# Optimization experiments

Hardware: AMD Instinct MI355X
Metric: run time of the kernel (lower is better)

Reference implementation:

```python
import math
import jax, jax.numpy as jnp
from jax import lax

D_MODEL = 1024
BATCH = 1
SEQ = 16384
DEPTH = 1
DEC_BATCH = 32
DEC_SEQ = 32
PAST_LEN = 1024

CHUNK = 64
Q_BLOCK = 128
SSM_WIDTH = D_MODEL // 2
SSM_GROUP = 16
SSM_GROUPS = SSM_WIDTH // SSM_GROUP
SSM_STATE = 64
DT_MIN = 1e-3
DT_MAX = 1e-1
MLA_HEADS = 4
QK_NOPE = 128
QK_ROPE = 64
V_HEAD = 128
MLA_WIDTH = MLA_HEADS * V_HEAD
Q_LORA = 384
KV_LORA = 256
ROPE_THETA = 10000.0
MLA_SCALE = (QK_NOPE + QK_ROPE) ** -0.5
IN_WIDTH = SSM_WIDTH + Q_LORA + KV_LORA + QK_ROPE
MIX_WIDTH = SSM_WIDTH + MLA_WIDTH
N_MEM = 256
X_HEADS = 4
X_HEAD_DIM = D_MODEL // X_HEADS
D_FF = 4 * D_MODEL
ALPHA = (2 * DEPTH) ** 0.25
BETA = (8 * DEPTH) ** -0.25
EPS = 1e-5
NEG_INF = -1e30


def _layer_norm(x, g, b):
    xf = x.astype(jnp.float32)
    mu = jnp.mean(xf, -1, keepdims=True)
    var = jnp.mean(jnp.square(xf - mu), -1, keepdims=True)
    return ((xf - mu) * lax.rsqrt(var + EPS) * g.astype(jnp.float32) + b.astype(jnp.float32)).astype(x.dtype)


def _rms_norm(x, g):
    xf = x.astype(jnp.float32)
    return (xf * lax.rsqrt(jnp.mean(xf * xf, -1, keepdims=True) + EPS) * g.astype(jnp.float32)).astype(x.dtype)


def _rope(x, pos):
    half = QK_ROPE // 2
    inv = ROPE_THETA ** (-jnp.arange(half, dtype=jnp.float32) / half)
    ang = pos.astype(jnp.float32)[:, None] * inv[None, :]
    cos = jnp.cos(ang)[None, :, None, :]
    sin = jnp.sin(ang)[None, :, None, :]
    xf = x.astype(jnp.float32)
    x1, x2 = xf[..., :half], xf[..., half:]
    return jnp.concatenate([x1 * cos - x2 * sin, x2 * cos + x1 * sin], -1).astype(x.dtype)


def _chunk_attend(q, k, v, q_pos, k_pos):
    s = jnp.einsum('bqhd,bkhd->bhqk', q, k).astype(jnp.float32) * MLA_SCALE
    mask = (k_pos // CHUNK)[None, :] <= (q_pos // CHUNK)[:, None]
    s = jnp.where(mask[None, None], s, NEG_INF)
    p = jax.nn.softmax(s, axis=-1).astype(v.dtype)
    return jnp.einsum('bhqk,bkhd->bqhd', p, v)


def _blocked_attend(q, k, v, q_pos, k_pos):
    b, s, hh, dk = q.shape
    nblk = s // Q_BLOCK
    qb = jnp.moveaxis(q.reshape(b, nblk, Q_BLOCK, hh, dk), 1, 0)
    pb = q_pos.reshape(nblk, Q_BLOCK)
    ob = lax.map(lambda qp: _chunk_attend(qp[0], k, v, qp[1], k_pos), (qb, pb))
    return jnp.moveaxis(ob, 0, 1).reshape(b, s, hh, v.shape[-1])


def _s5_scan(u, h0_re, h0_im, a_re, a_im, b_re, b_im, c_re, c_im, d_skip, log_dt):
    nb, s = u.shape[:2]
    f32 = jnp.float32
    ug = u.astype(f32).reshape(nb, s, SSM_GROUPS, SSM_GROUP)
    ar, ai = a_re.astype(f32), a_im.astype(f32)
    dt = jnp.exp(log_dt.astype(f32))[:, None]
    mag = jnp.exp(ar * dt)
    lb_re, lb_im = mag * jnp.cos(ai * dt), mag * jnp.sin(ai * dt)
    nr, ni = lb_re - 1.0, lb_im
    den = ar * ar + ai * ai
    f_re, f_im = (nr * ar + ni * ai) / den, (ni * ar - nr * ai) / den
    br, bi = b_re.astype(f32), b_im.astype(f32)
    bb_re = f_re[..., None] * br - f_im[..., None] * bi
    bb_im = f_re[..., None] * bi + f_im[..., None] * br
    bu_re = jnp.einsum('gph,bsgh->bsgp', bb_re, ug)
    bu_im = jnp.einsum('gph,bsgh->bsgp', bb_im, ug)
    h0r, h0i = h0_re.astype(f32), h0_im.astype(f32)
    bu_re = bu_re.at[:, 0].add(lb_re * h0r - lb_im * h0i)
    bu_im = bu_im.at[:, 0].add(lb_re * h0i + lb_im * h0r)
    a_seq_re = jnp.broadcast_to(lb_re, bu_re.shape)
    a_seq_im = jnp.broadcast_to(lb_im, bu_im.shape)

    def combine(e1, e2):
        a1r, a1i, b1r, b1i = e1
        a2r, a2i, b2r, b2i = e2
        return (a1r * a2r - a1i * a2i, a1r * a2i + a1i * a2r,
                a2r * b1r - a2i * b1i + b2r, a2r * b1i + a2i * b1r + b2i)

    _, _, xr, xi = lax.associative_scan(combine, (a_seq_re, a_seq_im, bu_re, bu_im), axis=1)
    y = (jnp.einsum('ghp,bsgp->bsgh', c_re.astype(f32), xr)
         - jnp.einsum('ghp,bsgp->bsgh', c_im.astype(f32), xi)
         + d_skip.astype(f32) * ug)
    return y.reshape(nb, s, SSM_WIDTH).astype(u.dtype), xr[:, -1], xi[:, -1]


def _token_mixer(h, pos, past_ckv, past_kpe, ssm0_re, ssm0_im, block_sweep,
                 w_in, g_q, w_q_up, g_kv, w_kv_up, a_re, a_im, b_re, b_im, c_re, c_im,
                 d_skip, log_dt, w_glu, g_out_ssm, g_out_mla, w_o):
    nb, s = h.shape[:2]
    proj = jnp.einsum('bsd,de->bse', h, w_in)
    u, c_q, c_kv, k_pe = jnp.split(
        proj, [SSM_WIDTH, SSM_WIDTH + Q_LORA, SSM_WIDTH + Q_LORA + KV_LORA], axis=-1)
    y_ssm, ssm_re, ssm_im = _s5_scan(u, ssm0_re, ssm0_im, a_re, a_im, b_re, b_im,
                                     c_re, c_im, d_skip, log_dt)
    g = jnp.einsum('bsc,ce->bse', jax.nn.gelu(y_ssm), w_glu)
    o_ssm = g[..., :SSM_WIDTH] * jax.nn.sigmoid(g[..., SSM_WIDTH:])
    q = jnp.einsum('bsr,rhe->bshe', _rms_norm(c_q, g_q), w_q_up)
    q = jnp.concatenate([q[..., :QK_NOPE], _rope(q[..., QK_NOPE:], pos)], -1)
    ckv_new = _rms_norm(c_kv, g_kv)
    kpe_new = _rope(k_pe[:, :, None, :], pos)[:, :, 0, :]
    if past_ckv is None:
        ckv_all, kpe_all, k_pos = ckv_new, kpe_new, pos
    else:
        past_len = past_ckv.shape[1]
        ckv_all = jnp.concatenate([past_ckv.astype(ckv_new.dtype), ckv_new], 1)
        kpe_all = jnp.concatenate([past_kpe.astype(kpe_new.dtype), kpe_new], 1)
        k_pos = jnp.concatenate([jnp.arange(past_len, dtype=jnp.int32), pos])
    kv = jnp.einsum('bsr,rhe->bshe', ckv_all, w_kv_up)
    k = jnp.concatenate(
        [kv[..., :QK_NOPE], jnp.broadcast_to(kpe_all[:, :, None, :], kv.shape[:3] + (QK_ROPE,))], -1)
    v = kv[..., QK_NOPE:]
    if block_sweep:
        attn = _blocked_attend(q, k, v, pos, k_pos)
    else:
        attn = _chunk_attend(q, k, v, pos, k_pos)
    o_mla = attn.reshape(nb, s, MLA_WIDTH)
    mixed = jnp.concatenate([_rms_norm(o_ssm, g_out_ssm), _rms_norm(o_mla, g_out_mla)], -1)
    return jnp.einsum('bsc,cd->bsd', mixed, w_o), ckv_new, kpe_new, ssm_re, ssm_im


def _mem_kv(mem, w_xk, w_xv):
    return (jnp.einsum('bmd,dhe->bmhe', mem, w_xk), jnp.einsum('bmd,dhe->bmhe', mem, w_xv))


def _mem_attend(h, mem_k, mem_v, w_xq, w_xo):
    q = jnp.einsum('bsd,dhe->bshe', h, w_xq)
    s = jnp.einsum('bshe,bmhe->bhsm', q, mem_k.astype(q.dtype)).astype(jnp.float32) * (X_HEAD_DIM ** -0.5)
    p = jax.nn.softmax(s, axis=-1).astype(q.dtype)
    o = jnp.einsum('bhsm,bmhe->bshe', p, mem_v.astype(q.dtype))
    return jnp.einsum('bshe,hed->bsd', o, w_xo)


def _sq_relu_mlp(h, w_ff1, w_ff2):
    z = jax.nn.relu(jnp.einsum('bsd,df->bsf', h, w_ff1))
    return jnp.einsum('bsf,fd->bsd', z * z, w_ff2)


def _layer(h, pos, past_ckv, past_kpe, ssm0_re, ssm0_im, mem_k, mem_v, block_sweep,
           w_in, g_q, w_q_up, g_kv, w_kv_up, a_re, a_im, b_re, b_im, c_re, c_im, d_skip,
           log_dt, w_glu, g_out_ssm, g_out_mla, w_o, w_xq, w_xo, w_ff1, w_ff2, ln_g, ln_b):
    a, ckv, kpe, sr, si = _token_mixer(
        h, pos, past_ckv, past_kpe, ssm0_re, ssm0_im, block_sweep,
        w_in, g_q, w_q_up, g_kv, w_kv_up, a_re, a_im, b_re, b_im, c_re, c_im,
        d_skip, log_dt, w_glu, g_out_ssm, g_out_mla, w_o)
    h = _layer_norm(ALPHA * h + a, ln_g[0], ln_b[0])
    h = _layer_norm(ALPHA * h + _mem_attend(h, mem_k, mem_v, w_xq, w_xo), ln_g[1], ln_b[1])
    h = _layer_norm(ALPHA * h + _sq_relu_mlp(h, w_ff1, w_ff2), ln_g[2], ln_b[2])
    return h, ckv, kpe, sr, si


def setup_inputs(seed: int = 0) -> dict:
    key = jax.random.key(seed)
    ks = iter(jax.random.split(key, 40))
    f32 = jnp.float32

    def nrm(shape, scale):
        return jax.random.normal(next(ks), shape, f32) * scale

    L, G, P, H = DEPTH, SSM_GROUPS, SSM_STATE, SSM_GROUP
    n = jnp.arange(P, dtype=f32)
    log_dt = math.log(DT_MIN) + jax.random.uniform(next(ks), (L, G), f32) * (math.log(DT_MAX) - math.log(DT_MIN))
    return {
        "x_prompt": nrm((BATCH, SEQ, D_MODEL), 1.0),
        "x_sample": nrm((DEC_BATCH, DEC_SEQ, D_MODEL), 1.0),
        "mem_prompt": nrm((BATCH, N_MEM, D_MODEL), 1.0),
        "cache_mla_ckv": nrm((L, DEC_BATCH, PAST_LEN, KV_LORA), 1.0),
        "cache_mla_kpe": nrm((L, DEC_BATCH, PAST_LEN, QK_ROPE), 1.0),
        "state_ssm_re": nrm((L, DEC_BATCH, G, P), 0.1),
        "state_ssm_im": nrm((L, DEC_BATCH, G, P), 0.1),
        "cache_mem_k": nrm((L, DEC_BATCH, N_MEM, X_HEADS, X_HEAD_DIM), 1.0),
        "cache_mem_v": nrm((L, DEC_BATCH, N_MEM, X_HEADS, X_HEAD_DIM), 1.0),
        "w_in": nrm((L, D_MODEL, IN_WIDTH), D_MODEL ** -0.5),
        "g_q": 1.0 + nrm((L, Q_LORA), 0.01),
        "w_q_up": nrm((L, Q_LORA, MLA_HEADS, QK_NOPE + QK_ROPE), Q_LORA ** -0.5),
        "g_kv": 1.0 + nrm((L, KV_LORA), 0.01),
        "w_kv_up": nrm((L, KV_LORA, MLA_HEADS, QK_NOPE + V_HEAD), KV_LORA ** -0.5),
        "a_re": -0.5 + nrm((L, G, P), 0.01),
        "a_im": math.pi * n + nrm((L, G, P), 0.01),
        "b_re": nrm((L, G, P, H), (2 * H) ** -0.5),
        "b_im": nrm((L, G, P, H), (2 * H) ** -0.5),
        "c_re": nrm((L, G, H, P), (2 * P) ** -0.5),
        "c_im": nrm((L, G, H, P), (2 * P) ** -0.5),
        "d_skip": nrm((L, G, H), 1.0),
        "log_dt": log_dt,
        "w_glu": nrm((L, SSM_WIDTH, 2 * SSM_WIDTH), SSM_WIDTH ** -0.5),
        "g_out_ssm": 1.0 + nrm((L, SSM_WIDTH), 0.01),
        "g_out_mla": 1.0 + nrm((L, MLA_WIDTH), 0.01),
        "w_o": nrm((L, MIX_WIDTH, D_MODEL), MIX_WIDTH ** -0.5 * BETA),
        "w_xq": nrm((L, D_MODEL, X_HEADS, X_HEAD_DIM), D_MODEL ** -0.5),
        "w_xk": nrm((L, D_MODEL, X_HEADS, X_HEAD_DIM), D_MODEL ** -0.5),
        "w_xv": nrm((L, D_MODEL, X_HEADS, X_HEAD_DIM), D_MODEL ** -0.5),
        "w_xo": nrm((L, X_HEADS, X_HEAD_DIM, D_MODEL), D_MODEL ** -0.5 * BETA),
        "w_ff1": nrm((L, D_MODEL, D_FF), D_MODEL ** -0.5),
        "w_ff2": nrm((L, D_FF, D_MODEL), D_FF ** -0.5 * BETA),
        "ln_g": 1.0 + nrm((L, 3, D_MODEL), 0.01),
        "ln_b": nrm((L, 3, D_MODEL), 0.01),
    }


def reference(x_prompt, x_sample, mem_prompt, cache_mla_ckv, cache_mla_kpe, state_ssm_re,
              state_ssm_im, cache_mem_k, cache_mem_v, w_in, g_q, w_q_up, g_kv, w_kv_up,
              a_re, a_im, b_re, b_im, c_re, c_im, d_skip, log_dt, w_glu, g_out_ssm,
# ... rest of the reference not shown
```

## Files before the change

### kernel.hip

```cpp
#include <hip/hip_runtime.h>
#include <hip/hip_cooperative_groups.h>
#include <cstdio>
#include <cstdint>
namespace cg = cooperative_groups;

#ifndef N_LAUNCH_MODE
#define N_LAUNCH_MODE 1
#endif

#define LAS __attribute__((address_space(3)))
#define PG8_LAS LAS
typedef unsigned short bf16_t;
typedef short bf16x8 __attribute__((ext_vector_type(8)));
typedef float f32x4 __attribute__((ext_vector_type(4)));
typedef float f32x16 __attribute__((ext_vector_type(16)));
typedef unsigned u32x4 __attribute__((ext_vector_type(4)));
typedef unsigned u32x2 __attribute__((ext_vector_type(2)));

constexpr int TP = 16384, TS = 1024, MTOK = TP + TS;
constexpr int DM = 1024, NPAST = 1024, KVS = 1056;
constexpr int KVROWS = TP + 32 * KVS;
constexpr int KVPAD = KVROWS + 64;
constexpr float EPSN = 1e-5f;
constexpr float ALPHA = 1.189207115002721f;
constexpr float LOG2E = 1.4426950408889634f;
constexpr float QSCALE = 0.07216878364870322f * LOG2E;
constexpr float XSCALE = 0.0625f * LOG2E;

constexpr size_t O_Y = 0, O_CKVP = 17825792, O_KPEP = 22020096, O_SREP = 23068672, O_SIMP = 23070720, O_MKP = 23072768,
                 O_MVP = 23334912, O_CKVS = 23597056, O_KPES = 23859200, O_SRES = 23924736, O_SIMS = 23990272;

constexpr size_t MiB = 1u << 20;
constexpr size_t al256(size_t x) { return (x + 255) & ~(size_t)255; }
constexpr size_t W_WIN = 0;
constexpr size_t W_WQ = W_WIN + al256(1280 * 1024 * 2);
constexpr size_t W_WK = W_WQ + al256(768 * 384 * 2);
constexpr size_t W_WV = W_WK + al256(512 * 256 * 2);
constexpr size_t W_WGLU = W_WV + al256(512 * 256 * 2);
constexpr size_t W_WO = W_WGLU + al256(1024 * 512 * 2);
constexpr size_t W_WXQ = W_WO + 2 * MiB;
constexpr size_t W_WXK = W_WXQ + 2 * MiB;
constexpr size_t W_WXV = W_WXK + 2 * MiB;
constexpr size_t W_WXO = W_WXV + 2 * MiB;
constexpr size_t W_WFF1 = W_WXO + 2 * MiB;
constexpr size_t W_WFF2 = W_WFF1 + 8 * MiB;
constexpr size_t W_CSXQ = W_WFF2 + 8 * MiB;
constexpr size_t W_BWXQ = W_CSXQ + 4096;
constexpr size_t W_CSFF1 = W_BWXQ + 4096;
constexpr size_t W_BWFF1 = W_CSFF1 + 16384;
constexpr size_t W_LAM = W_BWFF1 + 16384;
constexpr size_t W_LAM64 = W_LAM + 16384;
constexpr size_t W_BB = W_LAM64 + 16384;
constexpr size_t W_MEMB = W_BB + 2 * 32 * 64 * 16 * 4;
constexpr size_t W_XK0 = W_MEMB + 256 * 1024 * 2;
constexpr size_t W_XVT0 = W_XK0 + 256 * 1024 * 2;
constexpr size_t W_STSSM = W_XVT0 + 256 * 1024 * 2;
constexpr size_t W_STMLA = W_STSSM + al256(16 * MTOK * 4);
constexpr size_t W_ST1 = W_STMLA + al256(4 * MTOK * 4);
constexpr size_t W_ST2 = W_ST1 + al256(32 * MTOK * 4);
constexpr size_t W_SEND = W_ST2 + al256(32 * MTOK * 4);
constexpr size_t W_BAR = W_SEND + 256 * 2 * 2048 * 4;
constexpr size_t BAR_BYTES = 16384;
constexpr size_t W_ACT = (W_BAR + BAR_BYTES + MiB - 1) / MiB * MiB;
constexpr size_t A_KN = W_ACT, A_VT = W_ACT + 50 * MiB, A_Q = W_ACT + 100 * MiB, A_KPE = W_ACT + 126 * MiB, A_CKV = W_ACT + 133 * MiB,
                 A_CQN = W_ACT + 158 * MiB, A_MIX = W_ACT + 171 * MiB, A_PQ = W_ACT, A_XB = W_ACT + 51 * MiB, A_R1B = W_ACT,
                 A_XQ = W_ACT + 34 * MiB, A_XKS = W_ACT + 68 * MiB, A_XVTS = W_ACT + 84 * MiB, A_XO = W_ACT + 101 * MiB,
                 A_R2B = W_ACT + 140 * MiB, A_Z = W_ACT, WS_END = W_ACT + 205 * MiB;
static_assert(WS_END <= 256 * MiB, "workspace");
static_assert((size_t)KVPAD * 512 * 2 <= 50 * MiB && (size_t)MTOK * 768 * 2 <= 26 * MiB && (size_t)KVPAD * 64 * 2 <= 7 * MiB && (size_t)KVPAD * 256 * 2 <= 25 * MiB &&
              (size_t)MTOK * 384 * 2 <= 13 * MiB && (size_t)MTOK * 1024 * 2 <= 34 * MiB && (size_t)MTOK * 768 * 4 <= 51 * MiB && (size_t)MTOK * 4096 * 2 <= 136 * MiB, "regions");

constexpr int LDS_BYTES = 141312 + 64;

__constant__ double c_invrev[32] = {0.15915494309189535,0.11934937021124886,0.089499401608891013,0.067115083005227255,0.050329212104487035,0.037741584717419771,0.028302195830623399,0.02122365276477766,0.015915494309189534,0.011934937021124886,0.0089499401608891024,0.0067115083005227253,0.0050329212104487037,0.0037741584717419772,0.0028302195830623399,0.0021223652764777662,0.0015915494309189536,0.0011934937021124885,0.00089499401608891024,0.0006711508300522726,0.00050329212104487033,0.00037741584717419774,0.00028302195830623395,0.00021223652764777661,0.00015915494309189535,0.00011934937021124886,8.9499401608891018e-05,6.7115083005227254e-05,5.0329212104487035e-05,3.7741584717419777e-05,2.8302195830623396e-05,2.1223652764777659e-05};

__device__ __forceinline__ unsigned cvt_pk_bf16(float lo, float hi) { unsigned r; asm volatile("v_cvt_pk_bf16_f32 %0, %1, %2" : "=v"(r) : "v"(lo), "v"(hi)); return r; }
__device__ __forceinline__ u32x2 pack4(f32x4 v) { u32x2 w; w.x = cvt_pk_bf16(v[0], v[1]); w.y = cvt_pk_bf16(v[2], v[3]); return w; }
__device__ __forceinline__ float bf16_round(float x) { return __uint_as_float(cvt_pk_bf16(x, 0.f) << 16); }
__device__ __forceinline__ void rope_cs(int pos, int i, float& c, float& s) {
    double rev = (double)pos * c_invrev[i]; rev -= __builtin_floor(rev); const float r = (float)rev;
    s = __builtin_amdgcn_sinf(r); c = __builtin_amdgcn_cosf(r);
}
__device__ __forceinline__ int tok_pos(int row) { return row < TP ? row : NPAST + ((row - TP) & 31); }
__device__ __forceinline__ int swap23(int r) { return (r & ~12) | ((r & 4) << 1) | ((r & 8) >> 1); }
__device__ __forceinline__ int tok_kvrow(int row) { return row < TP ? row : TP + ((row - TP) >> 5) * KVS + NPAST + ((row - TP) & 31); }

struct Args { const float* in[34]; float* out; unsigned char* ws; int ph_lo, ph_hi; };
struct Frame {
    const Args* a; float* out; unsigned char* ws; LAS unsigned char* lds;
    int tid, lane, wid, G, bid;
};

namespace pg8 {
constexpr int BM = 256, BK = 64, HALF = 128, HTB = HALF * BK * 2, STAGE_BYTES = 8 * HTB, NXCD = 8, WGM = 8;
__host__ __device__ __forceinline__ int lds_byte(int r, int c) { const int st = (r >> 4) * 2 + (c >> 5), rr = r & 15, cc = c & 31, ob = rr * 64 + cc * 2; return st * 1024 + (ob ^ (((ob >> 9) & 1) << 5)); }
__host__ __device__ __forceinline__ void stage_rc(int b, int& R, int& C) { const int st = b / 1024, sb = b % 1024, swz = sb ^ (((sb >> 9) & 1) << 5); R = (st >> 1) * 16 + swz / 64; C = (st & 1) * 32 + (swz % 64) / 2; }
__host__ __device__ __forceinline__ int perm32(int rho) { const int n = rho >> 4, i = rho & 15; return 8 * (i >> 2) + 4 * n + (i & 3); }
struct Unit { int pm, pn, idx, ko; };
struct Gemm { const bf16_t* A; const bf16_t* Bt; int M, N, K, LD; };
struct StaticOrder {
    int nM, nN, nwg, G, c;
    __device__ __forceinline__ void init(int M, int N, int G_, int c_, int rot) { nM = M / BM; nN = N / BM; nwg = nM * nN; G = G_; c = (c_ + rot) % G_; }
    __device__ __forceinline__ bool next(int i, Unit& u) const {
        const long L = (long)i * G + c; if (L >= nwg) return false;
        int wgid = (int)L; { const int q = nwg / NXCD, r = nwg % NXCD, xcd = wgid % NXCD, off = wgid / NXCD; wgid = (xcd < r ? xcd * (q + 1) : r * (q + 1) + (xcd - r) * q) + off; }
        const int nig = WGM * nN, gid = wgid / nig, fm = gid * WGM, gsz = (nM - fm) < WGM ? (nM - fm) : WGM;
        u.pm = fm + ((wgid % nig) % gsz); u.pn = (wgid % nig) / gsz; u.idx = i; u.ko = 0; return true;
    }
    __device__ __forceinline__ void a_ready(const Unit&) const {}
    __device__ __forceinline__ void done(const Unit&) const {}
};
struct SplitKOrder {
    int nt, nN, ns, ks, G, c;
    __device__ __forceinline__ bool next(int i, Unit& u) const { const int L = i * G + c; if (L >= nt * ns) return false; const int t = L % nt, s = L / nt; u.pm = t / nN; u.pn = t % nN; u.idx = i; u.ko = s * ks; return true; }
    __device__ __forceinline__ void a_ready(const Unit&) const {}
    __device__ __forceinline__ void done(const Unit&) const {}
};
template <class Epi, class Sched, bool ALIGN_EPI = false, bool SP2 = false>
__device__ __forceinline__ void gemm_phase(PG8_LAS unsigned char* lds, const Gemm g, const Sched& S, const Epi& E) {
    const int tid = threadIdx.x, wid = __builtin_amdgcn_readfirstlane(tid >> 6), lane = tid & 63, wr = wid >> 2, wc = wid & 3, fr = lane & 15, fq = lane >> 4;
    int K_ = g.K; asm volatile("" : "+s"(K_)); const int K = K_, nt = K / BK, LD = g.LD ? g.LD : K;
    unsigned voffA[2], voffB[2];
#pragma unroll
    for (int i = 0; i < 2; ++i) { int R, C; stage_rc(tid * 16 + i * 8192, R, C); const int Rb = Epi::PERM ? ((R & ~31) + perm32(R & 31)) : R;
        voffA[i] = (unsigned)(R * LD + C) * 2u; voffB[i] = (unsigned)(Rb * LD + C) * 2u; }
    const size_t kstep = (size_t)(BK * 2);
    const size_t hstep = (size_t)HALF * LD * 2;
    const size_t tstep = 2 * hstep;
    const unsigned ldsw = (unsigned)wid * 1024u;
    const int aoff = lds_byte(wr * 64 + fr, fq * 8), boff = lds_byte(wc * 32 + fr, fq * 8);
#define PG8_SA(b, h) (((b) * 2 + (h)) * HTB)
#define PG8_SB(b, h) ((4 + (b) * 2 + (h)) * HTB)
#define PG8_STAGE(bufoff, gbase, voff) do { _Pragma("unroll") for (int _i = 0; _i < 2; ++_i) \
        __builtin_amdgcn_global_load_lds((const unsigned*)((const char*)(gbase) + (voff)[_i]), (PG8_LAS unsigned*)(lds + (bufoff) + ldsw + _i * 8192), 16, 0, 0); } while (0)
#define PG8_LDA(dst, b, h) do { _Pragma("unroll") for (int m = 0; m < 4; ++m) _Pragma("unroll") for (int k = 0; k < 2; ++k) dst[m][k] = *(const PG8_LAS bf16x8*)(lds + PG8_SA(b, h) + aoff + m * 2048 + k * 1024); } while (0)
#define PG8_LDB(dst, b, h) do { _Pragma("unroll") for (int n = 0; n < 2; ++n) _Pragma("unroll") for (int k = 0; k < 2; ++k) dst[n][k] = *(const PG8_LAS bf16x8*)(lds + PG8_SB(b, h) + boff + n * 2048 + k * 1024); } while (0)
#define PG8_MMA(ai, bj, At, Bt) do { __builtin_amdgcn_s_setprio(1); _Pragma("unroll") for (int m = 0; m < 4; ++m) _Pragma("unroll") for (int n = 0; n < 2; ++n) _Pragma("unroll") for (int k = 0; k < 2; ++k) \
        acc[ai][bj][m][n] = __builtin_amdgcn_mfma_f32_16x16x32_bf16(Bt[n][k], At[m][k], acc[ai][bj][m][n], 0, 0, 0); __builtin_amdgcn_s_setprio(0); } while (0)
#define PG8_WAIT_V(n) asm volatile("s_waitcnt vmcnt(" #n ")" ::: "memory")
#define PG8_WAIT_L(n) asm volatile("s_waitcnt lgkmcnt(" #n ")" ::: "memory")
#define PG8_BAR __builtin_amdgcn_s_barrier()
#define PG8_SCHED __builtin_amdgcn_sched_barrier(0)
    Unit cur, nxt; int ui = 0;
    if (!S.next(0, cur)) return;
    f32x4 acc[2][2][4][2];
#pragma unroll
    for (int a = 0; a < 2; ++a)
#pragma unroll
        for (int b = 0; b < 2; ++b)
#pragma unroll
            for (int m = 0; m < 4; ++m)
#pragma unroll
                for (int n = 0; n < 2; ++n) acc[a][b][m][n] = (f32x4){0.f, 0.f, 0.f, 0.f};
    bf16x8 At[4][2], B0[2][2], B1[2][2];
    const char* cA = (const char*)g.A + (size_t)cur.pm * tstep + (size_t)cur.ko * 2; const char* cB = (const char*)g.Bt + (size_t)cur.pn * tstep + (size_t)cur.ko * 2;
    S.a_ready(cur);
    if constexpr (SP2) {
        PG8_STAGE(PG8_SB(0, 0), cB, voffB); PG8_STAGE(PG8_SB(0, 1), cB + hstep, voffB); PG8_STAGE(PG8_SA(0, 0), cA, voffA); PG8_STAGE(PG8_SA(0, 1), cA + hstep, voffA);
        if (wr == 1) PG8_BAR;
        PG8_WAIT_V(2); PG8_BAR;
        PG8_STAGE(PG8_SB(1, 0), cB + kstep, voffB); PG8_STAGE(PG8_SA(1, 0), cA + kstep, voffA); PG8_STAGE(PG8_SB(1, 1), cB + hstep + kstep, voffB);
        PG8_WAIT_V(6); PG8_BAR;
    } else {
        PG8_STAGE(PG8_SB(0, 0), cB, voffB); PG8_STAGE(PG8_SA(0, 0), cA, voffA); PG8_STAGE(PG8_SB(0, 1), cB + hstep, voffB); PG8_STAGE(PG8_SA(0, 1), cA + hstep, voffA);
        if (wr == 1) PG8_BAR;
        PG8_WAIT_V(4); PG8_BAR;
        PG8_STAGE(PG8_SB(1, 0), cB + kstep, voffB); PG8_STAGE(PG8_SA(1, 0), cA + kstep, voffA); PG8_STAGE(PG8_SB(1, 1), cB + hstep + kstep, voffB);
        PG8_WAIT_V(6); PG8_BAR;
    }
    for (;;) {
        const bool has_next = S.next(ui + 1, nxt);
        const char* nA = has_next ? (const char*)g.A + (size_t)nxt.pm * tstep + (size_t)nxt.ko * 2 : cA; const char* nB = has_next ? (const char*)g.Bt + (size_t)nxt.pn * tstep + (size_t)nxt.ko * 2 : cB;
        for (int t = 0; t < nt; t += 2) {
            const bool last = (t == nt - 2);
            if constexpr (Epi::MIDK) { if (t == (nt >> 1)) E.mid(acc, cur, wr, fr); }
            const char* a1 = cA + (size_t)(t + 1) * kstep;
            const char* a2 = last ? nA : cA + (size_t)(t + 2) * kstep; const char* b2 = last ? nB : cB + (size_t)(t + 2) * kstep;
            const char* a3 = a2 + kstep; const char* b3 = b2 + kstep;
            if (last && has_next) S.a_ready(nxt);
            if constexpr (SP2) {
            PG8_LDB(B0, 0, 0); PG8_LDB(B1, 0, 1); PG8_SCHED; PG8_LDA(At, 0, 0); PG8_STAGE(PG8_SA(1, 1), a1 + hstep, voffA);
            PG8_WAIT_V(8); PG8_WAIT_L(0); PG8_BAR; PG8_MMA(0, 0, At, B0); PG8_MMA(0, 1, At, B1); PG8_BAR; PG8_SCHED;
            PG8_LDA(At, 0, 1); PG8_STAGE(PG8_SB(0, 0), b2, voffB); PG8_STAGE(PG8_SB(0, 1), b2 + hstep, voffB); PG8_STAGE(PG8_SA(0, 0), a2, voffA);
            PG8_WAIT_V(8); PG8_WAIT_L(0); PG8_BAR; PG8_MMA(1, 0, At, B0); PG8_MMA(1, 1, At, B1); PG8_BAR; PG8_SCHED;
            PG8_LDB(B0, 1, 0); PG8_LDB(B1, 1, 1); PG8_SCHED; PG8_LDA(At, 1, 0); PG8_STAGE(PG8_SA(0, 1), a2 + hstep, voffA);
            PG8_WAIT_V(8); PG8_WAIT_L(0); PG8_BAR; PG8_MMA(0, 0, At, B0); PG8_MMA(0, 1, At, B1); PG8_BAR; PG8_SCHED;
            PG8_LDA(At, 1, 1); PG8_STAGE(PG8_SB(1, 0), b3, voffB); PG8_STAGE(PG8_SB(1, 1), b3 + hstep, voffB); PG8_STAGE(PG8_SA(1, 0), a3, voffA);
            PG8_WAIT_V(8); PG8_WAIT_L(0); PG8_BAR; PG8_MMA(1, 0, At, B0); PG8_MMA(1, 1, At, B1); PG8_BAR; PG8_SCHED;
            } else {
            PG8_LDB(B0, 0, 0); PG8_SCHED; PG8_LDA(At, 0, 0); PG8_STAGE(PG8_SA(1, 1), a1 + hstep, voffA);
            PG8_WAIT_L(8); PG8_BAR; PG8_WAIT_L(0); PG8_MMA(0, 0, At, B0); PG8_BAR; PG8_SCHED;
            PG8_LDB(B1, 0, 1); PG8_STAGE(PG8_SB(0, 0), b2, voffB);
            PG8_BAR; PG8_WAIT_L(0); PG8_MMA(0, 1, At, B1); PG8_BAR;
            PG8_LDA(At, 0, 1); PG8_STAGE(PG8_SA(0, 0), a2, voffA);
            PG8_BAR; PG8_WAIT_L(0); PG8_MMA(1, 0, At, B0); PG8_BAR; PG8_SCHED;
            PG8_STAGE(PG8_SB(0, 1), b2 + hstep, voffB);
            PG8_WAIT_V(6); PG8_BAR; PG8_MMA(1, 1, At, B1); PG8_BAR;
            PG8_LDB(B0, 1, 0); PG8_SCHED; PG8_LDA(At, 1, 0); PG8_STAGE(PG8_SA(0, 1), a2 + hstep, voffA);
            PG8_WAIT_L(8); PG8_BAR; PG8_WAIT_L(0); PG8_MMA(0, 0, At, B0); PG8_BAR; PG8_SCHED;
            PG8_LDB(B1, 1, 1); PG8_STAGE(PG8_SB(1, 0), b3, voffB);
            PG8_BAR; PG8_WAIT_L(0); PG8_MMA(0, 1, At, B1); PG8_BAR;
            PG8_LDA(At, 1, 1); PG8_STAGE(PG8_SA(1, 0), a3, voffA);
            PG8_BAR; PG8_WAIT_L(0); PG8_MMA(1, 0, At, B0); PG8_BAR; PG8_SCHED;
            PG8_STAGE(PG8_SB(1, 1), b3 + hstep, voffB);
            PG8_WAIT_V(6); PG8_BAR; PG8_MMA(1, 1, At, B1); PG8_BAR;
            }
        }
        if constexpr (ALIGN_EPI) { if (wr == 0) PG8_BAR; }
        if constexpr (!Epi::AFTER_DRAIN) { E(acc, cur, wr, wc, fr, fq); S.done(cur); }
        if (!has_next) break;
#pragma unroll
        for (int a = 0; a < 2; ++a)
#pragma unroll
            for (int b = 0; b < 2; ++b)
#pragma unroll
                for (int m = 0; m < 4; ++m)
#pragma unroll
                    for (int n = 0; n < 2; ++n) acc[a][b][m][n] = (f32x4){0.f, 0.f, 0.f, 0.f};
        cur = nxt; cA = nA; cB = nB; ++ui;
        if constexpr (ALIGN_EPI) { if (wr == 1) PG8_BAR; }
    }
    PG8_WAIT_V(0);
    if constexpr (!ALIGN_EPI) { if (wr == 0) PG8_BAR; }
    PG8_BAR;
    if constexpr (Epi::AFTER_DRAIN) { E.fused(acc, cur, wr, wc, fr, fq, lds, wid, lane); S.done(cur); }
#undef PG8_SA
#undef PG8_SB
#undef PG8_STAGE
#undef PG8_LDA
#undef PG8_LDB
#undef PG8_MMA
#undef PG8_WAIT_V
#undef PG8_WAIT_L
#undef PG8_BAR
#undef PG8_SCHED
}
}
using pg8::Unit;
typedef f32x4 Acc[2][2][4][2];
#define EPI_ROWS _Pragma("unroll") for (int ai = 0; ai < 2; ++ai) _Pragma("unroll") for (int m = 0; m < 4; ++m)
#define EPI_COLS _Pragma("unroll") for (int bj = 0; bj < 2; ++bj) _Pragma("unroll") for (int n = 0; n < 2; ++n)

struct EpiProj {
    static constexpr bool PERM = false, AFTER_DRAIN = false, MIDK = false;
    float* U; float* PQ;
    __device__ __forceinline__ void operator()(const Acc& acc, const Unit& u, int wr, int wc, int fr, int fq) const {
        const bool isu = u.pn < 2; float* base = isu ? U : PQ; const int ld = isu ? 512 : 768; const int c0 = (isu ? u.pn : u.pn - 2) * 256 + wc * 32 + 4 * fq;
        EPI_ROWS { const int row = u.pm * 256 + ai * 128 + wr * 64 + m * 16 + fr; float* rp = base + (size_t)row * ld + c0;
            EPI_COLS *(f32x4*)(rp + bj * 128 + n * 16) = acc[ai][bj][m][n]; }
    }
};
struct EpiSlab {
    static constexpr bool PERM = false, AFTER_DRAIN = false, MIDK = false;
    float* S;
    __device__ __forceinline__ void operator()(const Acc& acc, const Unit& u, int wr, int wc, int fr, int fq) const {
        float* base = S + (size_t)(u.ko >> 9) * 1024 * 1024 + u.pn * 256 + wc * 32 + 4 * fq;
        EPI_ROWS { const int row = u.pm * 256 + ai * 128 + wr * 64 + m * 16 + fr;
            EPI_COLS *(f32x4*)(base + (size_t)row * 1024 + bj * 128 + n * 16) = acc[ai][bj][m][n]; }
    }
};
template <bool VT> struct EpiStore {
// ... 538 lines not shown

struct XcdBarrier {
    unsigned* bar; unsigned x;
    volatile LAS unsigned* st;
};

__device__ __forceinline__ XcdBarrier xcd_barrier_post(unsigned* bar, volatile LAS unsigned* st) {
    XcdBarrier b; b.bar = bar; b.x = xb_xcc_id(); b.st = st;
    if (threadIdx.x == 0) (void)xb_add(&bar[XB_XCNT(b.x)], 1u);
    return b;
}
__device__ __forceinline__ void xcd_barrier_complete(unsigned* bar, unsigned x, unsigned& nloc, unsigned& nx) {
    const unsigned G = gridDim.x * gridDim.y * gridDim.z;
    unsigned sum, cnt, mine, sp = 0u;
    for (;;) {
        sum = 0u; cnt = 0u; mine = 0u;
#pragma unroll
        for (unsigned j = 0; j < 16; ++j) { const unsigned c = xb_ld(&bar[XB_XCNT(j)]); sum += c; cnt += (c > 0u) ? 1u : 0u; mine = (j == x) ? c : mine; }
        if (sum == G) break;
        __builtin_amdgcn_s_sleep(1);
        if ((++sp & 255u) == 0u) { if (xb_ld(&bar[XB_TMO])) break; if (sp > XB_SPIN_CAP) { atomicAdd(&bar[XB_TMO], 1u); break; } }
    }
    nloc = mine > 0u ? mine : 1u; nx = cnt > 0u ? cnt : 1u;
}

__device__ __forceinline__ void xcd_barrier(const XcdBarrier& b) {
    asm volatile("s_waitcnt vmcnt(0)" ::: "memory");
    __syncthreads();
    if (threadIdx.x == 0) {
        unsigned* bar = b.bar;
        __builtin_amdgcn_s_waitcnt(0);
        unsigned nloc = b.st[0], nx = b.st[1];
        if (nloc == 0u) { xcd_barrier_complete(bar, b.x, nloc, nx); b.st[0] = nloc; b.st[1] = nx; }
        const unsigned old = xb_add(&bar[XB_XSUB(b.x)], 1u);
        const unsigned gen = old / nloc;
        if (old + 1u == (gen + 1u) * nloc) {
            __builtin_amdgcn_fence(__ATOMIC_RELEASE, "agent");
            asm volatile("s_waitcnt vmcnt(0)" ::: "memory");
            const unsigned og = xb_add(&bar[XB_TOP], 1u);
            const unsigned tg = og / nx;
            if (og + 1u == (tg + 1u) * nx) xb_add(&bar[XB_TOPGEN], 1u);
            else XB_SPIN(xb_ld(&bar[XB_TOPGEN]) == tg, bar);
            __builtin_amdgcn_fence(__ATOMIC_ACQUIRE, "agent");
            xb_add(&bar[XB_XGEN(b.x)], 1u);
            asm volatile("s_waitcnt vmcnt(0)" ::: "memory");
        } else {
            XB_SPIN(xb_ld(&bar[XB_XGEN(b.x)]) == gen, bar);
            __builtin_amdgcn_fence(__ATOMIC_ACQUIRE, "agent");
            asm volatile("s_waitcnt vmcnt(0)" ::: "memory");
        }
    }
    __syncthreads();
}

constexpr int NPHASE = 13;
#ifndef PHASE_MASK
#define PHASE_MASK 0x1FFF
#endif
#ifndef SUBMASK
#define SUBMASK 0xFF
#endif
#define SUB(j) if ((SUBMASK >> (j)) & 1)
#ifndef DUP_MASK
#define DUP_MASK 0
#endif
#define DUP(k) _Pragma("unroll") for (int rep_ = 0; rep_ < (((DUP_MASK >> (k)) & 1) ? 2 : 1); ++rep_)
#define PH(k) if (!((PHASE_MASK >> (k)) & 1)) break;
using pg8::Gemm; using pg8::StaticOrder;
#define RUN_GEMM_LN(EPI, gm, e, PS_, PQ_) do { StaticOrder S_; S_.init((gm).M, (gm).N, F.G, F.bid, 0); ln_fill_tab(S_, PS_, PQ_, (LAS float*)(F.lds + 131072)); pg8::gemm_phase<EPI, StaticOrder, true, true>(F.lds, gm, S_, e); } while (0)
#define RUN_GEMM(EPI, gm, e, rot) do { StaticOrder S_; S_.init((gm).M, (gm).N, F.G, F.bid, rot); pg8::gemm_phase<EPI, StaticOrder, true, true>(F.lds, gm, S_, e); } while (0)

#define WS (F.ws)
#define U (F.a->out)
#define YG ((bf16_t*)((unsigned char*)F.a->out + 36 * MiB))
#define STSSM ((float*)(WS + W_STSSM))
#define STMLA ((float*)(WS + W_STMLA))
#define ST1 ((float*)(WS + W_ST1))
#define ST2 ((float*)(WS + W_ST2))
#define KN ((bf16_t*)(WS + A_KN))
#define VT ((bf16_t*)(WS + A_VT))
#define Q ((bf16_t*)(WS + A_Q))
#define KPE ((bf16_t*)(WS + A_KPE))
#define MIX ((bf16_t*)(WS + A_MIX))
#define R (F.a->out + O_Y)
__global__ void __launch_bounds__(512, 2) fwd_kernel(Args a) {
    extern __shared__ __attribute__((aligned(16))) unsigned char lds_raw[];
    Frame F;
    F.a = (const Args*)__builtin_amdgcn_kernarg_segment_ptr();
    F.out = a.out; F.ws = a.ws; F.lds = (LAS unsigned char*)lds_raw; F.tid = threadIdx.x; F.lane = F.tid & 63; F.wid = __builtin_amdgcn_readfirstlane(F.tid >> 6); F.G = gridDim.x; F.bid = blockIdx.x;
    const int lo = a.ph_lo, hi = a.ph_hi;
    volatile LAS unsigned* bst = (volatile LAS unsigned*)(F.lds + LDS_BYTES - 16);
    if (F.tid < 2) bst[F.tid] = 0u;
    __syncthreads();
    (void)xcd_barrier_post((unsigned*)(WS + W_BAR), bst);
    if (hi > 1000) cg::this_grid().sync();
#define GSYNC(k) if ((k) + 1 < hi) { XcdBarrier b_; b_.bar = (unsigned*)(F.a->ws + W_BAR); b_.x = xb_xcc_id(); b_.st = (volatile LAS unsigned*)(F.lds + LDS_BYTES - 16); xcd_barrier(b_); }
        if (((PHASE_MASK >> 0) & 1) && lo <= 0 && 0 < hi) DUP(0) { prologue(F); }
        if (lo <= 0 && 0 < hi) GSYNC(0)
        if (((PHASE_MASK >> 1) & 1) && lo <= 1 && 1 < hi) DUP(1) { {
            SUB(0) { Gemm g{(const bf16_t*)(WS + A_XB), (const bf16_t*)(WS + W_WIN), MTOK, 1280, 1024}; EpiProj e{U, (float*)(WS + A_PQ)}; RUN_GEMM(EpiProj, g, e, 0); }
            SUB(1) { Gemm g{(const bf16_t*)(WS + W_MEMB), (const bf16_t*)(WS + W_WXK), 256, 1024, 1024}; EpiStore<false> e{(bf16_t*)(WS + W_XK0), 1024, F.a->out + O_MKP, 1024, nullptr, 0, 1}; RUN_GEMM(EpiStore<false>, g, e, 172); }
            SUB(2) { Gemm g{(const bf16_t*)(WS + W_WXV), (const bf16_t*)(WS + W_MEMB), 1024, 256, 1024}; EpiStore<false> e{(bf16_t*)(WS + W_XVT0), 256, nullptr, 0, F.a->out + O_MVP, 1024, 0}; RUN_GEMM(EpiStore<false>, g, e, 168); }
            if (F.G > 92) { if (F.bid >= 92) cvt_caches(F, F.bid - 92, F.G - 92); } else cvt_caches(F, F.bid, F.G);
        } }
        if (lo <= 1 && 1 < hi) GSYNC(1)
        if (((PHASE_MASK >> 2) & 1) && lo <= 2 && 2 < hi) DUP(2) { post_rows(F); ssm_pass_a(F); }
        if (lo <= 2 && 2 < hi) GSYNC(2)
        if (((PHASE_MASK >> 3) & 1) && lo <= 3 && 3 < hi) DUP(3) { {
            SUB(0) ssm_pass_b(F, F.bid - (F.G - 4)); __syncthreads();
            SUB(1) { Gemm g{(const bf16_t*)(WS + A_CQN), (const bf16_t*)(WS + W_WQ), MTOK, 768, 384}; EpiQ e{Q}; RUN_GEMM(EpiQ, g, e, 0); }
            SUB(2) { Gemm g{(const bf16_t*)(WS + A_CKV), (const bf16_t*)(WS + W_WK), KVROWS, 512, 256}; EpiStore<false> e{KN, 512, nullptr, 0, nullptr, 0, 1}; RUN_GEMM(EpiStore<false>, g, e, 52); }
            SUB(3) { Gemm g{(const bf16_t*)(WS + W_WV), (const bf16_t*)(WS + A_CKV), 512, KVROWS, 256}; EpiStore<false> e{VT, KVPAD, nullptr, 0, nullptr, 0, 0}; RUN_GEMM(EpiStore<false>, g, e, 172); }
        } }
        if (lo <= 3 && 3 < hi) GSYNC(3)
        if (((PHASE_MASK >> 4) & 1) && lo <= 4 && 4 < hi) DUP(4) { ssm_pass_c(F); }
        if (lo <= 4 && 4 < hi) GSYNC(4)
        if (((PHASE_MASK >> 5) & 1) && lo <= 5 && 5 < hi) DUP(5) { {
            SUB(0) { Gemm g{YG, (const bf16_t*)(WS + W_WGLU), MTOK, 1024, 512}; EpiGlu e{MIX, STSSM}; RUN_GEMM(EpiGlu, g, e, 0); }
            SUB(1) DUP(13) for (int it = F.bid; it < 256; it += F.G) { const int y = it >> 2, h = it & 3;
                for (int pass = 0; pass < 2; ++pass) { const int x = pass ? y : 127 - y, q0 = x * 128, rg = F.wid & 3;
                    attn_unit<192, 128, 128, false>(F.lds, Q + (size_t)q0 * 768 + h * 192, 768, KN + h * 128, 512, KPE, VT + (size_t)(h * 128) * KVPAD, KVPAD,
                                                    (q0 >> 6) + 2, 64 * ((q0 >> 6) + (rg >> 1) + 1), MIX + (size_t)q0 * 1024 + 512 + h * 128, 1024, STMLA + (size_t)h * MTOK + q0, 128); } }
            SUB(2) DUP(14) for (int it = F.G - 1 - F.bid; it < 128; it += F.G) { const int b = it >> 2, h = it & 3, q0 = TP + b * 32, k0 = TP + b * KVS, rg = F.wid & 3;
                attn_unit<192, 128, 128, false>(F.lds, Q + (size_t)q0 * 768 + h * 192, 768, KN + (size_t)k0 * 512 + h * 128, 512, KPE + (size_t)k0 * 64, VT + (size_t)(h * 128) * KVPAD + k0, KVPAD,
                                                17, rg == 0 ? KVS : 0, MIX + (size_t)q0 * 1024 + 512 + h * 128, 1024, STMLA + (size_t)h * MTOK + q0, 32); }
        } }
        if (lo <= 5 && 5 < hi) GSYNC(5)
        if (((PHASE_MASK >> 6) & 1) && lo <= 6 && 6 < hi) DUP(6) { {
            { Gemm g{MIX, (const bf16_t*)(WS + W_WO), MTOK, 1024, 1024};
              LAS float* tab = (LAS float*)(F.lds + 131072);
              EpiRes<0> e{F.a->in[0], F.a->in[1], R, (bf16_t*)(WS + A_R1B), nullptr, nullptr, nullptr, nullptr, ST1, ST1 + 16 * MTOK, tab};
              StaticOrder S_; S_.init(g.M, g.N, F.G, F.bid, 0); Unit u0;
              if (S_.next(0, u0)) wo_fill_tab(u0, STSSM, STMLA, tab);
              if (S_.next(1, u0)) wo_fill_tab(u0, STSSM, STMLA, tab);
              __syncthreads();
              pg8::gemm_phase<EpiRes<0>, StaticOrder, true, true>(F.lds, g, S_, e); }
            if (F.G > 16) { if (F.bid >= 16) cvt_memcache(F, F.bid - 16, F.G - 16); } else cvt_memcache(F, F.bid, F.G);
        } }
        if (lo <= 6 && 6 < hi) GSYNC(6)
        if (((PHASE_MASK >> 7) & 1) && lo <= 7 && 7 < hi) DUP(7) { { Gemm g{(const bf16_t*)(WS + A_R1B), (const bf16_t*)(WS + W_WXQ), MTOK, 1024, 1024};
            EpiLnAct<0> e{(const LAS float*)(F.lds + 131072), (const float*)(WS + W_CSXQ), (const float*)(WS + W_BWXQ), (bf16_t*)(WS + A_XQ), 1024}; RUN_GEMM_LN(EpiLnAct<0>, g, e, ST1, ST1 + 16 * MTOK); } }
        if (lo <= 7 && 7 < hi) GSYNC(7)
        if (((PHASE_MASK >> 8) & 1) && lo <= 8 && 8 < hi) DUP(8) { {
            const bf16_t* XQ = (const bf16_t*)(WS + A_XQ); bf16_t* XO = (bf16_t*)(WS + A_XO);
            for (int it = F.bid; it < 640; it += F.G) {
                if (it < 512) { const int x = it >> 2, h = it & 3, q0 = x * 128;
                    attn_unit<256, 256, 256, true>(F.lds, XQ + (size_t)q0 * 1024 + h * 256, 1024, (const bf16_t*)(WS + W_XK0) + h * 256, 1024, nullptr, (const bf16_t*)(WS + W_XVT0) + (size_t)h * 65536, 256,
                                                   4, 256, XO + (size_t)q0 * 1024 + h * 256, 1024, nullptr, 128); }
                else { const int b = (it - 512) >> 2, h = it & 3, q0 = TP + b * 32, rg = F.wid & 3;
                    attn_unit<256, 256, 256, true>(F.lds, XQ + (size_t)q0 * 1024 + h * 256, 1024, (const bf16_t*)(WS + A_XKS) + (size_t)b * 262144 + h * 256, 1024, nullptr,
                                                   (const bf16_t*)(WS + A_XVTS) + (size_t)(b * 4 + h) * 65536, 256, 4, rg == 0 ? 256 : 0, XO + (size_t)q0 * 1024 + h * 256, 1024, nullptr, 32); } }
        } }
        if (lo <= 8 && 8 < hi) GSYNC(8)
        if (((PHASE_MASK >> 9) & 1) && lo <= 9 && 9 < hi) DUP(9) { { Gemm g{(const bf16_t*)(WS + A_XO), (const bf16_t*)(WS + W_WXO), MTOK, 1024, 1024};
            EpiRes<1> e{nullptr, nullptr, R, (bf16_t*)(WS + A_R2B), nullptr, nullptr, F.a->in[32], F.a->in[33], ST2, ST2 + 16 * MTOK, (const LAS float*)(F.lds + 131072)}; RUN_GEMM_LN(EpiRes<1>, g, e, ST1, ST1 + 16 * MTOK); } }
        if (lo <= 9 && 9 < hi) GSYNC(9)
        if (((PHASE_MASK >> 10) & 1) && lo <= 10 && 10 < hi) DUP(10) { { Gemm g{(const bf16_t*)(WS + A_R2B), (const bf16_t*)(WS + W_WFF1), MTOK, 4096, 1024};
            EpiLnAct<1> e{(const LAS float*)(F.lds + 131072), (const float*)(WS + W_CSFF1), (const float*)(WS + W_BWFF1), (bf16_t*)(WS + A_Z), 4096}; RUN_GEMM_LN(EpiLnAct<1>, g, e, ST2, ST2 + 16 * MTOK); } }
        if (lo <= 10 && 10 < hi) GSYNC(10)
        if (((PHASE_MASK >> 11) & 1) && lo <= 11 && 11 < hi) DUP(11) { { Gemm g{(const bf16_t*)(WS + A_Z), (const bf16_t*)(WS + W_WFF2), TP, 1024, 4096};
            EpiRes<1> e{nullptr, nullptr, R, nullptr, nullptr, nullptr, F.a->in[32] + 1024, F.a->in[33] + 1024, ST1, ST1 + 16 * MTOK, (const LAS float*)(F.lds + 131072)}; RUN_GEMM_LN(EpiRes<1>, g, e, ST2, ST2 + 16 * MTOK); }
          { Gemm g{(const bf16_t*)(WS + A_Z) + (size_t)TP * 4096, (const bf16_t*)(WS + W_WFF2), TS, 1024, 512, 4096};
            pg8::SplitKOrder S_{16, 4, 8, 512, F.G, F.bid}; EpiSlab e{(float*)(WS + A_R2B)}; pg8::gemm_phase<EpiSlab, pg8::SplitKOrder, true, true>(F.lds, g, S_, e); } }
        if (lo <= 11 && 11 < hi) GSYNC(11)
        if (((PHASE_MASK >> 12) & 1) && lo <= 12 && 12 < hi) DUP(12) { final_ln(F); }
}

#undef WS
#undef U
#undef YG
#undef STSSM
#undef STMLA
#undef ST1
#undef ST2
#undef KN
#undef VT
#undef Q
#undef KPE
#undef MIX
#undef R
extern "C" void kernel_launch(void* const* d_in, const int* in_sizes, int n_in, void* d_out, int out_size, void* d_ws, size_t ws_size, hipStream_t stream) {
    static int grid = 0;
    if (grid == 0) {
        int dev = 0, cus = 0, per_cu = 0;
        (void)hipGetDevice(&dev); (void)hipDeviceGetAttribute(&cus, hipDeviceAttributeMultiprocessorCount, dev);
        if (hipFuncSetAttribute((const void*)fwd_kernel, hipFuncAttributeMaxDynamicSharedMemorySize, LDS_BYTES) != hipSuccess) fprintf(stderr, "kernel_launch: hipFuncSetAttribute failed\n");
        if (hipOccupancyMaxActiveBlocksPerMultiprocessor(&per_cu, (const void*)fwd_kernel, 512, LDS_BYTES) != hipSuccess || per_cu < 1) { fprintf(stderr, "kernel_launch: occupancy query says %d\n", per_cu); per_cu = 1; }
        (void)hipGetLastError();
        grid = cus > 0 ? cus : 256;
        if (n_in != 34 || ws_size < WS_END) fprintf(stderr, "kernel_launch: unexpected n_in %d / ws_size %zu (need %zu)\n", n_in, ws_size, (size_t)WS_END);
    }
    if (hipMemsetAsync((char*)d_ws + W_BAR, 0, BAR_BYTES, stream) != hipSuccess) fprintf(stderr, "kernel_launch: memset failed\n");
    Args a{};
    for (int i = 0; i < 34; ++i) a.in[i] = (const float*)d_in[i];
    a.out = (float*)d_out; a.ws = (unsigned char*)d_ws;
#if N_LAUNCH_MODE == 1
    a.ph_lo = 0; a.ph_hi = NPHASE;
    void* args[] = {&a};
    hipError_t e = hipLaunchCooperativeKernel((const void*)fwd_kernel, dim3(grid), dim3(512), args, LDS_BYTES, stream);
    if (e != hipSuccess) fprintf(stderr, "cooperative launch failed: %s (grid %d)\n", hipGetErrorString(e), grid);
#else
    for (int ph = 0; ph < NPHASE; ++ph) { a.ph_lo = ph; a.ph_hi = ph + 1; hipLaunchKernelGGL(fwd_kernel, dim3(grid), dim3(512), LDS_BYTES, stream, a); }
#endif
}
```

Measured before the change: 1.468 ms.

## Overlap sample-token output projection with FF1 phase using counter-based handoff

When the grid has at least 80 blocks, the output-projection GEMM in phase 9 now covers only the prompt tokens. The 16 sample-token tiles move into phase 10, where the last 16 blocks compute them while the other blocks run FF1 on prompt tokens. Each of those 16 blocks bumps a global atomic counter when its tile is done. The first 64 blocks then spin on that counter and compute the sample-token FF1 tiles. This is meant to remove the tail imbalance and idle time caused by the small sample-token slice at the grid barrier. The cost is a spin-wait with a bounded timeout that could break out early, and it assumes the counter is reset between calls.

```diff
diff --git a/kernel.hip b/kernel.hip
--- a/kernel.hip
+++ b/kernel.hip
@@ -107,6 +107,12 @@
         const int nig = WGM * nN, gid = wgid / nig, fm = gid * WGM, gsz = (nM - fm) < WGM ? (nM - fm) : WGM;
         u.pm = fm + ((wgid % nig) % gsz); u.pn = (wgid % nig) / gsz; u.idx = i; u.ko = 0; return true;
     }
+    __device__ __forceinline__ void a_ready(const Unit&) const {}
+    __device__ __forceinline__ void done(const Unit&) const {}
+};
+struct OneUnitOrder {
+    int pm, pn;
+    __device__ __forceinline__ bool next(int i, Unit& u) const { if (i > 0) return false; u.pm = pm; u.pn = pn; u.idx = 0; u.ko = 0; return true; }
     __device__ __forceinline__ void a_ready(const Unit&) const {}
     __device__ __forceinline__ void done(const Unit&) const {}
 };
@@ -951,11 +957,31 @@
                                                    (const bf16_t*)(WS + A_XVTS) + (size_t)(b * 4 + h) * 65536, 256, 4, rg == 0 ? 256 : 0, XO + (size_t)q0 * 1024 + h * 256, 1024, nullptr, 32); } }
         } }
         if (lo <= 8 && 8 < hi) GSYNC(8)
-        if (((PHASE_MASK >> 9) & 1) && lo <= 9 && 9 < hi) DUP(9) { { Gemm g{(const bf16_t*)(WS + A_XO), (const bf16_t*)(WS + W_WXO), MTOK, 1024, 1024};
+        if (((PHASE_MASK >> 9) & 1) && lo <= 9 && 9 < hi) DUP(9) { { Gemm g{(const bf16_t*)(WS + A_XO), (const bf16_t*)(WS + W_WXO), (F.G >= 80) ? TP : MTOK, 1024, 1024};
             EpiRes<1> e{nullptr, nullptr, R, (bf16_t*)(WS + A_R2B), nullptr, nullptr, F.a->in[32], F.a->in[33], ST2, ST2 + 16 * MTOK, (const LAS float*)(F.lds + 131072)}; RUN_GEMM_LN(EpiRes<1>, g, e, ST1, ST1 + 16 * MTOK); } }
         if (lo <= 9 && 9 < hi) GSYNC(9)
-        if (((PHASE_MASK >> 10) & 1) && lo <= 10 && 10 < hi) DUP(10) { { Gemm g{(const bf16_t*)(WS + A_R2B), (const bf16_t*)(WS + W_WFF1), MTOK, 4096, 1024};
-            EpiLnAct<1> e{(const LAS float*)(F.lds + 131072), (const float*)(WS + W_CSFF1), (const float*)(WS + W_BWFF1), (bf16_t*)(WS + A_Z), 4096}; RUN_GEMM_LN(EpiLnAct<1>, g, e, ST2, ST2 + 16 * MTOK); } }
+        if (((PHASE_MASK >> 10) & 1) && lo <= 10 && 10 < hi) DUP(10) { {
+            LAS float* tab = (LAS float*)(F.lds + 131072); unsigned* cnt = (unsigned*)(WS + W_BAR + 14336);
+            if (F.G >= 80 && F.bid >= F.G - 16) { const int u = F.bid - (F.G - 16); const int pm = TP / 256 + (u >> 2);
+                if (F.tid < 256) { float mu, rstd; ln_stats16(ST1, ST1 + 16 * MTOK, pm * 256 + F.tid, mu, rstd); tab[F.tid] = mu; tab[256 + F.tid] = rstd; }
+                __syncthreads();
+                Gemm gx{(const bf16_t*)(WS + A_XO), (const bf16_t*)(WS + W_WXO), MTOK, 1024, 1024}; pg8::OneUnitOrder Sx{pm, u & 3};
+                EpiRes<1> ex{nullptr, nullptr, R, (bf16_t*)(WS + A_R2B), nullptr, nullptr, F.a->in[32], F.a->in[33], ST2, ST2 + 16 * MTOK, tab};
+                pg8::gemm_phase<EpiRes<1>, pg8::OneUnitOrder, true, true>(F.lds, gx, Sx, ex);
+                asm volatile("s_waitcnt vmcnt(0)" ::: "memory"); __syncthreads();
+                if (F.tid == 0) { __builtin_amdgcn_fence(__ATOMIC_RELEASE, "agent"); asm volatile("s_waitcnt vmcnt(0)" ::: "memory"); __hip_atomic_fetch_add(cnt, 1u, __ATOMIC_RELAXED, __HIP_MEMORY_SCOPE_AGENT); }
+                __syncthreads(); }
+            EpiLnAct<1> e{tab, (const float*)(WS + W_CSFF1), (const float*)(WS + W_BWFF1), (bf16_t*)(WS + A_Z), 4096};
+            { Gemm g{(const bf16_t*)(WS + A_R2B), (const bf16_t*)(WS + W_WFF1), (F.G >= 80) ? TP : MTOK, 4096, 1024}; RUN_GEMM_LN(EpiLnAct<1>, g, e, ST2, ST2 + 16 * MTOK); }
+            if (F.G >= 80 && F.bid < 64) {
+                if (F.tid == 0) { unsigned sp = 0; while (__hip_atomic_load(cnt, __ATOMIC_RELAXED, __HIP_MEMORY_SCOPE_AGENT) < 16u) { __builtin_amdgcn_s_sleep(2); if (++sp > (1u << 22)) break; }
+                    __builtin_amdgcn_fence(__ATOMIC_ACQUIRE, "agent"); asm volatile("s_waitcnt vmcnt(0)" ::: "memory"); }
+                __syncthreads();
+                const int pm = TP / 256 + (F.bid >> 4);
+                if (F.tid < 256) { float mu, rstd; ln_stats16(ST2, ST2 + 16 * MTOK, pm * 256 + F.tid, mu, rstd); tab[F.tid] = mu; tab[256 + F.tid] = rstd; }
+                __syncthreads();
+                Gemm gs{(const bf16_t*)(WS + A_R2B), (const bf16_t*)(WS + W_WFF1), MTOK, 4096, 1024}; pg8::OneUnitOrder Ss{pm, F.bid & 15};
+                pg8::gemm_phase<EpiLnAct<1>, pg8::OneUnitOrder, true, true>(F.lds, gs, Ss, e); } } }
         if (lo <= 10 && 10 < hi) GSYNC(10)
         if (((PHASE_MASK >> 11) & 1) && lo <= 11 && 11 < hi) DUP(11) { { Gemm g{(const bf16_t*)(WS + A_Z), (const bf16_t*)(WS + W_WFF2), TP, 1024, 4096};
             EpiRes<1> e{nullptr, nullptr, R, nullptr, nullptr, nullptr, F.a->in[32] + 1024, F.a->in[33] + 1024, ST1, ST1 + 16 * MTOK, (const LAS float*)(F.lds + 131072)}; RUN_GEMM_LN(EpiRes<1>, g, e, ST2, ST2 + 16 * MTOK); }
```

New measurement: 1.451 ms. Within noise of the previous version (-1.1%).
